# Kernel optimization log

Measured on AMD Instinct MI355X. Metric: run time of the kernel, lower is better.

## Reference

```python
"""Hybrid diffusion / flow-matching backbone: 2 interleaved layers over latent tokens with a context prefix.

Layer i uses token mixer (i mod 2): 0 = differential attention (Diff-Transformer) with 2-D axial rotary
positions on the latent grid; 1 = FNet-style Fourier mixing over 8 channel groups. Every layer is followed
by a dense SwiGLU FFN. Every sub-layer uses sandwich RMSNorm (pre and post) with adaLN shift/scale/gate from
SiLU(c) (latent tokens) or SiLU(c_ctx) (context tokens) through the layer's linear map.
Context tokens share the trunk weights, read only context tokens, carry no position; latent queries attend
in one softmax to all latent keys plus all context keys.

Inputs:  x (BATCH, SEQ, D_MODEL), c (BATCH, D_MODEL), ctx (BATCH, CTX_LEN, D_MODEL), c_ctx (D_MODEL,), weights.
Output:  latent stream (BATCH, SEQ, D_MODEL).
"""
import math
import jax, jax.numpy as jnp
from jax import lax

D_MODEL = 2048
BATCH = 4
SEQ = 4096
DEPTH = 2

GRID_W = 64
CTX_LEN = 256
N_MIXERS = 2
N_ATTN_LAYERS = (DEPTH + N_MIXERS - 1) // N_MIXERS
N_FOURIER_LAYERS = DEPTH // N_MIXERS
HEAD_DIM = 64
VALUE_DIM = 2 * HEAD_DIM
N_HEADS = D_MODEL // VALUE_DIM
Q_WIDTH = N_HEADS * 2 * HEAD_DIM
ATTN_WIDTH = N_HEADS * VALUE_DIM
ATTN_SCALE = HEAD_DIM ** -0.5
Q_BLOCK = 128
ROPE_THETA = 10000.0
ROPE_FREQS = HEAD_DIM // 4
FOURIER_GROUPS = 8
FOURIER_WIDTH = D_MODEL
FOURIER_GROUP_DIM = FOURIER_WIDTH // FOURIER_GROUPS
FFN_HIDDEN = ((8 * D_MODEL // 3 + 255) // 256) * 256
RMS_EPS = 1e-6


def rms_norm(x, g):
    xf = x.astype(jnp.float32)
    y = xf * lax.rsqrt(jnp.mean(xf * xf, axis=-1, keepdims=True) + RMS_EPS)
    return (y * g.astype(jnp.float32)).astype(x.dtype)


def ada_params(cond, w_mod, b_mod):
    m = jax.nn.silu(cond) @ w_mod + b_mod
    return jnp.split(m[..., None, :], 6, axis=-1)


def modulate(h, shift, scale):
    return h * (1.0 + scale) + shift


def axial_rope_tables(n_tokens):
    rows_count = n_tokens // GRID_W
    row = jnp.repeat(jnp.arange(rows_count), GRID_W)
    col = jnp.tile(jnp.arange(GRID_W), rows_count)
    inv_freq = ROPE_THETA ** (-jnp.arange(ROPE_FREQS, dtype=jnp.float32) / ROPE_FREQS)
    ang = jnp.stack([row[:, None] * inv_freq, col[:, None] * inv_freq], axis=1)
    return jnp.cos(ang), jnp.sin(ang)


def apply_axial_rope(x, cos, sin):
    xs = x.reshape(x.shape[:-1] + (2, 2, ROPE_FREQS))
    xa, xb = xs[..., 0, :], xs[..., 1, :]
    c = cos[None, :, None, None].astype(x.dtype)
    s = sin[None, :, None, None].astype(x.dtype)
    out = jnp.stack([xa * c - xb * s, xb * c + xa * s], axis=-2)
    return out.reshape(x.shape)


def diff_attention(h_lat, h_ctx, w_qkv, w_o, lam, subln_g, lambda_init, cos, sin, with_ctx_queries):
    B, N, _ = h_lat.shape
    Lc = h_ctx.shape[1]
    lf = lam.astype(jnp.float32)
    lam_full = jnp.exp(jnp.sum(lf[0] * lf[1])) - jnp.exp(jnp.sum(lf[2] * lf[3])) + lambda_init

    q_l, k_l, v_l = jnp.split(h_lat @ w_qkv, [Q_WIDTH, 2 * Q_WIDTH], axis=-1)
    q_l = apply_axial_rope(q_l.reshape(B, N, N_HEADS, 2, HEAD_DIM), cos, sin)
    k_l = apply_axial_rope(k_l.reshape(B, N, N_HEADS, 2, HEAD_DIM), cos, sin)
    v_l = v_l.reshape(B, N, N_HEADS, VALUE_DIM)
    k_c, v_c = jnp.split(h_ctx @ w_qkv[:, Q_WIDTH:], 2, axis=-1)
    k_c = k_c.reshape(B, Lc, N_HEADS, 2, HEAD_DIM)
    v_c = v_c.reshape(B, Lc, N_HEADS, VALUE_DIM)
    k_all = jnp.concatenate([k_l, k_c], axis=1)
    v_all = jnp.concatenate([v_l, v_c], axis=1)

    def attend(q, k, v):
        s = jnp.einsum('bqhcd,bkhcd->bhcqk', q, k).astype(jnp.float32) * ATTN_SCALE
        p = jax.nn.softmax(s, axis=-1)
        a = (p[:, :, 0] - lam_full * p[:, :, 1]).astype(v.dtype)
        o = jnp.einsum('bhqk,bkhe->bqhe', a, v)
        o = rms_norm(o, subln_g) * (1.0 - lambda_init)
        return o.reshape(o.shape[0], o.shape[1], ATTN_WIDTH)

    n_blocks = N // Q_BLOCK
    q_blocks = q_l.reshape(B, n_blocks, Q_BLOCK, N_HEADS, 2, HEAD_DIM).swapaxes(0, 1)
    o_l = lax.map(lambda qb: attend(qb, k_all, v_all), q_blocks)
    y_l = o_l.swapaxes(0, 1).reshape(B, N, ATTN_WIDTH) @ w_o
    y_c = None
    if with_ctx_queries:
        q_c = (h_ctx @ w_qkv[:, :Q_WIDTH]).reshape(B, Lc, N_HEADS, 2, HEAD_DIM)
        y_c = attend(q_c, k_c, v_c) @ w_o
    return y_l, y_c


def fourier_mix(h, w_in, w_out):
    B, N, _ = h.shape
    u = (h @ w_in).reshape(B, N, FOURIER_GROUPS, FOURIER_GROUP_DIM).astype(jnp.float32)
    f = jnp.fft.fft2(u, axes=(1, 3), norm='ortho').real
    return f.astype(h.dtype).reshape(B, N, FOURIER_WIDTH) @ w_out


def swiglu(h, w_gu, w_down):
    g, u = jnp.split(h @ w_gu, 2, axis=-1)
    return (jax.nn.silu(g) * u) @ w_down


def setup_inputs(seed: int = 0) -> dict:
    key = jax.random.key(seed)
    ks = jax.random.split(key, 16)
    nrm = jax.random.normal
    D = D_MODEL
    return {
        'x': nrm(ks[0], (BATCH, SEQ, D), jnp.float32),
        'c': nrm(ks[1], (BATCH, D), jnp.float32),
        'ctx': nrm(ks[2], (BATCH, CTX_LEN, D), jnp.float32),
        'c_ctx': nrm(ks[3], (D,), jnp.float32),
        'mod_w': nrm(ks[4], (DEPTH, D, 6 * D), jnp.float32) * (0.5 * D ** -0.5),
        'mod_b': 0.01 * nrm(ks[5], (DEPTH, 6 * D), jnp.float32),
        'norm_g': 1.0 + 0.05 * nrm(ks[6], (DEPTH, 4, D), jnp.float32),
        'ffn_w_gu': nrm(ks[7], (DEPTH, D, 2 * FFN_HIDDEN), jnp.float32) * D ** -0.5,
        'ffn_w_down': nrm(ks[8], (DEPTH, FFN_HIDDEN, D), jnp.float32) * FFN_HIDDEN ** -0.5,
        'attn_w_qkv': nrm(ks[9], (N_ATTN_LAYERS, D, 2 * Q_WIDTH + ATTN_WIDTH), jnp.float32) * D ** -0.5,
        'attn_w_o': nrm(ks[10], (N_ATTN_LAYERS, ATTN_WIDTH, D), jnp.float32) * ATTN_WIDTH ** -0.5,
        'attn_lambda': 0.1 * nrm(ks[11], (N_ATTN_LAYERS, 4, HEAD_DIM), jnp.float32),
        'attn_subln_g': 1.0 + 0.05 * nrm(ks[12], (N_ATTN_LAYERS, VALUE_DIM), jnp.float32),
        'four_w_in': nrm(ks[13], (N_FOURIER_LAYERS, D, FOURIER_WIDTH), jnp.float32) * D ** -0.5,
        'four_w_out': nrm(ks[14], (N_FOURIER_LAYERS, FOURIER_WIDTH, D), jnp.float32) * FOURIER_WIDTH ** -0.5,
    }


def reference(x, c, ctx, c_ctx, mod_w, mod_b, norm_g, ffn_w_gu, ffn_w_down, attn_w_qkv, attn_w_o,
              attn_lambda, attn_subln_g, four_w_in, four_w_out):
    n_tokens = x.shape[1]
    cos, sin = axial_rope_tables(n_tokens)
    x_c = ctx
    last_ctx_reader = max(i for i in range(DEPTH) if i % N_MIXERS == 0)
    for i in range(DEPTH):
        j = i // N_MIXERS
        is_attn = (i % N_MIXERS) == 0
        ctx_update = i < last_ctx_reader
        need_h_c = ctx_update or (is_attn and i <= last_ctx_reader)
        g = norm_g[i]
        sh1, sc1, gt1, sh2, sc2, gt2 = ada_params(c, mod_w[i], mod_b[i])
        h_l = modulate(rms_norm(x, g[0]), sh1, sc1)
        if need_h_c:
            csh1, csc1, cgt1, csh2, csc2, cgt2 = ada_params(c_ctx, mod_w[i], mod_b[i])
            h_c = modulate(rms_norm(x_c, g[0]), csh1, csc1)
        if is_attn:
            lambda_init = 0.8 - 0.6 * math.exp(-0.3 * i)
            y_l, y_c = diff_attention(h_l, h_c, attn_w_qkv[j], attn_w_o[j], attn_lambda[j], attn_subln_g[j],
                                      lambda_init, cos, sin, ctx_update)
        else:
            y_l = fourier_mix(h_l, four_w_in[j], four_w_out[j])
            y_c = fourier_mix(h_c, four_w_in[j], four_w_out[j]) if ctx_update else None
        x = x + gt1 * rms_norm(y_l, g[1])
        x = x + gt2 * rms_norm(swiglu(modulate(rms_norm(x, g[2]), sh2, sc2), ffn_w_gu[i], ffn_w_down[i]), g[3])
        if ctx_update:
            x_c = x_c + cgt1 * rms_norm(y_c, g[1])
            x_c = x_c + cgt2 * rms_norm(swiglu(modulate(rms_norm(x_c, g[2]), csh2, csc2), ffn_w_gu[i], ffn_w_down[i]), g[3])
    return x
```

## Files before the change

### kernel.hip

```cpp
#include <hip/hip_runtime.h>
#include <hip/hip_cooperative_groups.h>
#include <cstdio>
#include <cstdint>
namespace cg = cooperative_groups;

#define LAS __attribute__((address_space(3)))
typedef unsigned short bf16_t;
typedef short bf16x8 __attribute__((ext_vector_type(8)));
typedef short s16x4 __attribute__((ext_vector_type(4)));
typedef float f32x4 __attribute__((ext_vector_type(4)));
typedef float f32x2 __attribute__((ext_vector_type(2)));
typedef float f32x16 __attribute__((ext_vector_type(16)));
typedef unsigned u32x4 __attribute__((ext_vector_type(4)));
typedef unsigned u32x2 __attribute__((ext_vector_type(2)));

constexpr int D = 2048, NB = 4, SEQ = 4096, M = NB * SEQ, LC = 256, MC = NB * LC, MT = M + MC;
constexpr int NH = 16, HD = 64, VD = 128, NQKV = 6144, FF = 5632, NGU = 2 * FF, SK = SEQ + LC;
constexpr float RMS_EPS = 1e-6f;
constexpr float QSCALE = 0.125f * 1.4426950408889634f;

constexpr size_t MiB = 1u << 20;
constexpr size_t WS_ADA = 1 * MiB;
constexpr size_t WS_ROPE = 1 * MiB + 768 * 1024;
constexpr size_t WS_D1 = 2 * MiB;
// ... 167 lines not shown
};
struct SchedCols {
    int G, c, nU, ldb;
    __device__ __forceinline__ bool next(int i, Unit& u) const {
        const int L = i * G + c; if (L >= nU) return false;
        size_t z = 0; asm volatile("" : "+s"(z));
        u.pm = 0; u.pn = L; u.aoff = z; u.boff = (size_t)L * BM * ldb * 2; u.coff = 0; return true;
    }
};
struct SchedChan {
    int G, c;
    __device__ __forceinline__ bool next(int i, Unit& u) const {
        const int L = i * G + c; if (L >= 512) return false;
        u.pm = L >> 3; u.pn = L & 7;
        size_t z = 0; asm volatile("" : "+s"(z));
        u.aoff = ((size_t)u.pm * BM * 4096 + u.pn * 512) * 2; u.boff = z; u.coff = (size_t)u.pm * BM * D + u.pn * BM; return true;
    }
};

struct EpiPlain {
    bf16_t* O; int ldc;
    __device__ __forceinline__ void operator()(const f32x4 (&acc)[2][2][4][2], const Unit& u, int wr, int wc, int fr, int fq) const {
        bf16_t* base = O + u.coff + (size_t)(wr * 64 + fr) * ldc + wc * 32 + 8 * fq;
#pragma unroll
        for (int ai = 0; ai < 2; ++ai)
#pragma unroll
            for (int m = 0; m < 4; ++m) { bf16_t* rowp = base + (size_t)(ai * HALF + m * 16) * ldc;
#pragma unroll
                for (int bj = 0; bj < 2; ++bj) { const f32x4 v0 = acc[ai][bj][m][0], v1 = acc[ai][bj][m][1];
                    u32x4 w; w.x = cvt_pk_bf16(v0[0], v0[1]); w.y = cvt_pk_bf16(v0[2], v0[3]); w.z = cvt_pk_bf16(v1[0], v1[1]); w.w = cvt_pk_bf16(v1[2], v1[3]);
                    *(u32x4*)(rowp + bj * HALF) = w; } }
    }
};
struct EpiSwiGLU {
    bf16_t* O;
    __device__ __forceinline__ void operator()(const f32x4 (&acc)[2][2][4][2], const Unit& u, int wr, int wc, int fr, int fq) const {
        bf16_t* base = O + (size_t)(u.pm * BM + wr * 64 + fr) * FF + u.pn * 128 + wc * 32 + 8 * fq;
#pragma unroll
        for (int ai = 0; ai < 2; ++ai)
#pragma unroll
            for (int m = 0; m < 4; ++m) { bf16_t* rowp = base + (size_t)(ai * HALF + m * 16) * FF;
                float o[8];
#pragma unroll
                for (int n = 0; n < 2; ++n)
#pragma unroll
                    for (int j = 0; j < 4; ++j) { const float gv = acc[ai][0][m][n][j], uv = acc[ai][1][m][n][j];
                        o[n * 4 + j] = gv * uv * __builtin_amdgcn_rcpf(1.f + __builtin_amdgcn_exp2f(-1.4426950408889634f * gv)); }
                u32x4 w; w.x = cvt_pk_bf16(o[0], o[1]); w.y = cvt_pk_bf16(o[2], o[3]); w.z = cvt_pk_bf16(o[4], o[5]); w.w = cvt_pk_bf16(o[6], o[7]);
                *(u32x4*)rowp = w; }
    }
};
struct EpiFft1 {
    bf16_t* A2; const f32x2* tw;
    __device__ __forceinline__ void operator()(const f32x4 (&acc)[2][2][4][2], const Unit& u, int wr, int wc, int fr, int fq) const {
#pragma unroll
        for (int bj = 0; bj < 2; ++bj) { const int gcol = u.pn * 8 + 4 * bj + wc, b = gcol >> 11, col = gcol & 2047;
#pragma unroll
            for (int m = 0; m < 4; ++m) { const int k1 = 16 * m + fr; float re[8], im[8];
#pragma unroll
                for (int n = 0; n < 2; ++n)
#pragma unroll
                    for (int j = 0; j < 4; ++j) { const int r = 2 * (8 * fq + 4 * n + j) + wr; const f32x2 t = tw[k1 * r];
                        const float ar = acc[0][bj][m][n][j], ai = acc[1][bj][m][n][j];
                        re[n * 4 + j] = ar * t.x + ai * t.y; im[n * 4 + j] = ai * t.x - ar * t.y; }
                bf16_t* dst = A2 + (((size_t)(b * 32 + (k1 >> 1)) * D + col) * 256) + (k1 & 1) * 128 + wr * 32 + 8 * fq;
                u32x4 w; w.x = cvt_pk_bf16(re[0], re[1]); w.y = cvt_pk_bf16(re[2], re[3]); w.z = cvt_pk_bf16(re[4], re[5]); w.w = cvt_pk_bf16(re[6], re[7]);
                *(u32x4*)dst = w;
                w.x = cvt_pk_bf16(im[0], im[1]); w.y = cvt_pk_bf16(im[2], im[3]); w.z = cvt_pk_bf16(im[4], im[5]); w.w = cvt_pk_bf16(im[6], im[7]);
                *(u32x4*)(dst + 64) = w; } }
    }
};
struct EpiFft2 {
    bf16_t* X;
    __device__ __forceinline__ void operator()(const f32x4 (&acc)[2][2][4][2], const Unit& u, int wr, int wc, int fr, int fq) const {
        const int bk = u.pn >> 3, b = bk >> 5, k1p = bk & 31, gq = u.pn & 7;
#pragma unroll
        for (int ai = 0; ai < 2; ++ai)
#pragma unroll
            for (int m = 0; m < 4; ++m) { const int k2 = 16 * m + fr, tok = b * SEQ + 2 * k1p + ai + 64 * k2;
                bf16_t* rowp = X + (size_t)tok * 4096 + gq * 512 + wr * 256 + wc * 32 + 8 * fq;
#pragma unroll
                for (int bj = 0; bj < 2; ++bj) { const f32x4 v0 = acc[ai][bj][m][0], v1 = acc[ai][bj][m][1];
                    u32x4 w; w.x = cvt_pk_bf16(v0[0], v0[1]); w.y = cvt_pk_bf16(v0[2], v0[3]); w.z = cvt_pk_bf16(v1[0], v1[1]); w.w = cvt_pk_bf16(v1[2], v1[3]);
                    *(u32x4*)(rowp + bj * HALF) = w; } }
    }
};
struct EpiQKV {
    bf16_t *Q, *K, *V; const float* rope;
    __device__ __forceinline__ void operator()(const f32x4 (&acc)[2][2][4][2], const Unit& u, int wr, int wc, int fr, int fq) const {
        const int sec = u.pn >> 3, h0 = (u.pn & 7) * 2;
        const bool latent = u.pm < 64;
        const int b = latent ? (u.pm >> 4) : (u.pm - 64);
        const int tok0 = (latent ? (u.pm & 15) * 256 : SEQ) + wr * 64 + fr;
        const int cm = wc >> 1, axis = wc & 1;
#pragma unroll
        for (int ai = 0; ai < 2; ++ai)
#pragma unroll
            for (int m = 0; m < 4; ++m) {
                const int tok = tok0 + ai * HALF + m * 16;
                f32x4 c4 = {1.f, 1.f, 1.f, 1.f}, s4 = {0.f, 0.f, 0.f, 0.f};
                if (sec < 2 && latent) { const int pos = axis ? (tok & 63) : (tok >> 6); c4 = *(const f32x4*)(rope + pos * 16 + 4 * fq); s4 = *(const f32x4*)(rope + 1024 + pos * 16 + 4 * fq); }
#pragma unroll
                for (int bj = 0; bj < 2; ++bj) {
                    const int h = h0 + bj;
                    f32x4 v0 = acc[ai][bj][m][0], v1 = acc[ai][bj][m][1];
                    bf16_t* dst;
                    if (sec < 2) {
                        const f32x4 a = v0 * c4 - v1 * s4, bb = v1 * c4 + v0 * s4; v0 = a; v1 = bb;
                        if (sec == 0) { v0 = v0 * QSCALE; v1 = v1 * QSCALE; dst = Q + ((size_t)(((b * NH + h) * 2 + cm) * SEQ + tok)) * HD + axis * 32 + 8 * fq; }
                        else dst = K + ((size_t)(((b * NH + h) * 2 + cm) * SK + tok)) * HD + axis * 32 + 8 * fq;
                    } else dst = V + ((size_t)((b * NH + h) * SK + tok)) * VD + wc * 32 + 8 * fq;
                    u32x4 w; w.x = cvt_pk_bf16(v0[0], v0[1]); w.y = cvt_pk_bf16(v0[2], v0[3]); w.z = cvt_pk_bf16(v1[0], v1[1]); w.w = cvt_pk_bf16(v1[2], v1[3]);
                    *(u32x4*)dst = w;
                }
            }
    }
};
}

namespace att {
constexpr int NT = SK / 64;
constexpr int PD = 3, NS = PD + 1;
constexpr int KSL = 16384, VSL = 16384;
constexpr int KR = 0, VR = NS * KSL;
constexpr int XCH = 0, OST = 65536, SUBG = 132 * 1024, LAMO = SUBG + 512;
static_assert(VR + NS * VSL <= SUBG, "attention rings overlap the constants");
constexpr float THR = 8.f;
__device__ __forceinline__ float xmax(float v) { auto rr = __builtin_amdgcn_permlane32_swap(__float_as_uint(v), __float_as_uint(v), false, false); return fmaxf(__uint_as_float(rr[0]), __uint_as_float(rr[1])); }
__device__ __forceinline__ float xsum(float v) { auto rr = __builtin_amdgcn_permlane32_swap(__float_as_uint(v), __float_as_uint(v), false, false); return __uint_as_float(rr[0]) + __uint_as_float(rr[1]); }
#define MX3(a, b, c) __builtin_fmaxf(__builtin_fmaxf((a), (b)), (c))

__device__ __forceinline__ void attn_unit(int b, int h, int qb, const bf16_t* Q, const bf16_t* K, const bf16_t* V, bf16_t* O, LAS unsigned char* lds) {
    int tid = threadIdx.x; asm volatile("" : "+v"(tid));
    const int lane = tid & 63, r32 = lane & 31, hi = lane >> 5; const int wid = __builtin_amdgcn_readfirstlane(tid >> 6);
    const int cm = wid >> 2, wq = wid & 3;
    const bf16_t* Qp = Q + ((size_t)(((b * NH + h) * 2 + cm) * SEQ + qb * 128 + wq * 32 + r32)) * HD + hi * 8;
    const int kkey = tid >> 3;
    const bf16_t* K0g = K + ((size_t)((b * NH + h) * 2) * SK) * HD + (size_t)kkey * HD + (((tid & 7) ^ ((kkey >> 1) & 7)) * 8);
    const bf16_t* K1g = K0g + (size_t)SK * HD;
    const bf16_t* Vg0 = V + (size_t)((b * NH + h) * SK) * VD + (size_t)((((tid >> 6) & 3) * 16) + ((tid >> 2) & 15)) * VD + (tid >> 8) * 32 + (tid & 3) * 8;
    const bf16_t* Vg1 = Vg0 + 64;
    const unsigned wbase = (unsigned)wid * 1024u;
    const unsigned lds_base = (unsigned)(size_t)lds;
    const int toff = (qb * 17) % NT;
#define GLDS16(gsrc, ldsoff) do { unsigned keep_; const unsigned dst_ = (unsigned)__builtin_amdgcn_readfirstlane((int)(lds_base + (ldsoff))); \
        asm volatile("s_mov_b32 %0, m0\n\ts_mov_b32 m0, %2\n\ts_nop 0\n\tglobal_load_lds_dwordx4 %1, off\n\ts_mov_b32 m0, %0" : "=&s"(keep_) : "v"(gsrc), "s"(dst_) : "memory"); } while (0)
#define ATT_TILE(t) ({ int tt_ = (t) + toff; if (tt_ >= NT) tt_ -= NT; if (tt_ >= NT) tt_ -= NT; tt_; })
#define ATT_DMAK(t, sl) do { const size_t ko_ = (size_t)ATT_TILE(t) * 64 * HD; \
        GLDS16(K0g + ko_, KR + (sl) * KSL + wbase); GLDS16(K1g + ko_, KR + (sl) * KSL + 8192 + wbase); } while (0)
#define ATT_DMAV(t, sl) do { const size_t vo_ = (size_t)ATT_TILE(t) * 64 * VD; \
        GLDS16(Vg0 + vo_, VR + (sl) * VSL + wbase); GLDS16(Vg1 + vo_, VR + (sl) * VSL + 8192 + wbase); } while (0)
#define ATT_WAITBAR(N) do { asm volatile("s_waitcnt vmcnt(%0)" :: "n"(N) : "memory"); __builtin_amdgcn_s_barrier(); } while (0)
    static_assert(PD == 3, "the DMA schedule below is written for PD = 3 (4-slot rings)");
    ATT_DMAK(0, 0); ATT_DMAK(1, 1); ATT_DMAV(0, 0); ATT_DMAK(2, 2); ATT_DMAV(1, 1); ATT_DMAK(3, 3); ATT_DMAV(2, 2);
    bf16x8 qr[4];
#pragma unroll
    for (int d0 = 0; d0 < 4; ++d0) qr[d0] = *(const bf16x8*)(Qp + d0 * 16);
    f32x16 o[4];
#pragma unroll
    for (int e = 0; e < 4; ++e) o[e] = (f32x16){};
    float mrun, lsum = 0.f;
    int kro4[4];
#pragma unroll
    for (int d0 = 0; d0 < 4; ++d0) kro4[d0] = cm * 8192 + r32 * 128 + (((2 * d0 + hi) ^ ((r32 >> 1) & 7)) * 16);
    const int vro = VR + ((lane >> 4) & 1) * 32 + (lane & 3) * 8 + (4 * hi + ((lane & 15) >> 2)) * 64;
#define ATT_QK(P0, P1, so) do { P0 = (f32x16){}; P1 = (f32x16){}; _Pragma("unroll") for (int d0 = 0; d0 < 4; ++d0) { \
        const bf16x8 k0_ = *(const LAS bf16x8*)(lds + (so) + kro4[d0]); const bf16x8 k1_ = *(const LAS bf16x8*)(lds + (so) + kro4[d0] + 4096); \
        P0 = __builtin_amdgcn_mfma_f32_32x32x16_bf16(k0_, qr[d0], P0, 0, 0, 0); P1 = __builtin_amdgcn_mfma_f32_32x32x16_bf16(k1_, qr[d0], P1, 0, 0, 0); } } while (0)
    f32x16 pA0, pA1, pB0, pB1;
    ATT_WAITBAR(12);
    ATT_QK(pA0, pA1, KR);
    { float a_ = -1e30f;
#pragma unroll
      for (int j = 0; j < 16; ++j) a_ = MX3(a_, pA0[j], pA1[j]);
      mrun = xmax(a_);
#pragma unroll
      for (int j = 0; j < 16; ++j) { pA0[j] = __builtin_amdgcn_exp2f(pA0[j] - mrun); pA1[j] = __builtin_amdgcn_exp2f(pA1[j] - mrun); } }
    asm volatile("s_waitcnt lgkmcnt(0)" ::: "memory"); __builtin_amdgcn_s_barrier();
    ATT_DMAK(4, 0);
    ATT_WAITBAR(8);
    bf16x8 kf[8];
#pragma unroll
    for (int d0 = 0; d0 < 4; ++d0) { kf[2 * d0] = *(const LAS bf16x8*)(lds + KR + 1 * KSL + kro4[d0]); kf[2 * d0 + 1] = *(const LAS bf16x8*)(lds + KR + 1 * KSL + kro4[d0] + 4096); }
    asm volatile("s_waitcnt lgkmcnt(0)" ::: "memory"); __builtin_amdgcn_s_barrier();
    int sl0 = 0, sl1 = 1;
#define SBAR() __builtin_amdgcn_sched_barrier(0)
#define VTR(ks, eb, half) __builtin_bit_cast(s16x4, __builtin_amdgcn_ds_read_tr16_b64_v4i16((LAS s16x4*)(lds + sl0 * VSL + vro + (eb) * 4096 + (ks) * 1024 + (half) * 512)))
#define ATT_STEP(P0, P1, N0, N1, t) do { \
        ATT_DMAK((t) + 5, sl1); ATT_DMAV((t) + 3, (sl0 == 0 ? NS - 1 : sl0 - 1)); \
        const int sl2_ = (sl1 == NS - 1) ? 0 : sl1 + 1; \
        s16x4 vl_[4][4], vh_[4][4]; \
        _Pragma("unroll") for (int eb = 0; eb < 4; ++eb) { vl_[0][eb] = VTR(0, eb, 0); vh_[0][eb] = VTR(0, eb, 1); } \
        SBAR(); \
        N0 = (f32x16){}; N1 = (f32x16){}; \
        float ls_ = 0.f; unsigned w0_[8], w1_[8]; \
        _Pragma("unroll") for (int i = 0; i < 8; ++i) { \
            if ((i & 1) == 0) N0 = __builtin_amdgcn_mfma_f32_32x32x16_bf16(kf[i], qr[i >> 1], N0, 0, 0, 0); \
            else              N1 = __builtin_amdgcn_mfma_f32_32x32x16_bf16(kf[i], qr[i >> 1], N1, 0, 0, 0); \
            ls_ += (P0[2 * i] + P0[2 * i + 1]) + (P1[2 * i] + P1[2 * i + 1]); \
            w0_[i] = cvt_pk_bf16(P0[2 * i], P0[2 * i + 1]); w1_[i] = cvt_pk_bf16(P1[2 * i], P1[2 * i + 1]); \
            SBAR(); } \
        lsum += ls_; \
        bf16x8 pa_[4]; \
        pa_[0] = __builtin_bit_cast(bf16x8, (u32x4){w0_[0], w0_[1], w0_[2], w0_[3]}); pa_[1] = __builtin_bit_cast(bf16x8, (u32x4){w0_[4], w0_[5], w0_[6], w0_[7]}); \
        pa_[2] = __builtin_bit_cast(bf16x8, (u32x4){w1_[0], w1_[1], w1_[2], w1_[3]}); pa_[3] = __builtin_bit_cast(bf16x8, (u32x4){w1_[4], w1_[5], w1_[6], w1_[7]}); \
        float al_ = 1.f; bool resc_ = false; float mxn_ = -1e30f; \
        _Pragma("unroll") for (int ks = 0; ks < 4; ++ks) { \
            _Pragma("unroll") for (int eb = 0; eb < 4; ++eb) { \
                const bf16x8 vf_ = (bf16x8){vl_[ks][eb][0], vl_[ks][eb][1], vl_[ks][eb][2], vl_[ks][eb][3], vh_[ks][eb][0], vh_[ks][eb][1], vh_[ks][eb][2], vh_[ks][eb][3]}; \
                o[eb] = __builtin_amdgcn_mfma_f32_32x32x16_bf16(vf_, pa_[ks], o[eb], 0, 0, 0); \
                if (ks < 3) { vl_[ks + 1][eb] = VTR(ks + 1, eb, 0); vh_[ks + 1][eb] = VTR(ks + 1, eb, 1); } \
                if (ks == 0) { _Pragma("unroll") for (int j = 0; j < 4; ++j) mxn_ = MX3(mxn_, N0[eb * 4 + j], N1[eb * 4 + j]); } \
                if (ks == 1 || ks == 3) { const int i_ = (ks >> 1) * 4 + eb; \
                    N0[2 * i_] = __builtin_amdgcn_exp2f(N0[2 * i_] - mrun); N0[2 * i_ + 1] = __builtin_amdgcn_exp2f(N0[2 * i_ + 1] - mrun); \
                    N1[2 * i_] = __builtin_amdgcn_exp2f(N1[2 * i_] - mrun); N1[2 * i_ + 1] = __builtin_amdgcn_exp2f(N1[2 * i_ + 1] - mrun); } \
                if (ks == 2) { kf[2 * eb] = *(const LAS bf16x8*)(lds + KR + sl2_ * KSL + kro4[eb]); kf[2 * eb + 1] = *(const LAS bf16x8*)(lds + KR + sl2_ * KSL + kro4[eb] + 4096); } \
                SBAR(); } \
            if (ks == 0) { mxn_ = xmax(mxn_); \
                if ((t) + 1 < NT && __any(mxn_ > mrun + THR)) { const float mn_ = fmaxf(mrun, mxn_); al_ = __builtin_amdgcn_exp2f(mrun - mn_); mrun = mn_; lsum *= al_; resc_ = true; } \
                SBAR(); } } \
        if (resc_) { _Pragma("unroll") for (int e = 0; e < 4; ++e) _Pragma("unroll") for (int i = 0; i < 16; ++i) o[e][i] *= al_; } \
        SBAR(); \
        asm volatile("s_waitcnt vmcnt(8) lgkmcnt(0)" ::: "memory"); __builtin_amdgcn_s_barrier(); \
        SBAR(); \
        sl0 = sl1; sl1 = sl2_; \
    } while (0)
    for (int t = 0; t < NT; t += 2) {
        ATT_STEP(pA0, pA1, pB0, pB1, t);
        ATT_STEP(pB0, pB1, pA0, pA1, t + 1);
    }
    asm volatile("s_waitcnt vmcnt(0)" ::: "memory"); __builtin_amdgcn_s_barrier();
#undef SBAR
#undef VTR
#undef ATT_STEP
#undef ATT_QK
#undef ATT_DMAK
#undef ATT_TILE
#undef GLDS16
#undef ATT_DMAV
#undef ATT_WAITBAR
    const float linv = 1.f / xsum(lsum);
    LAS float* xch = (LAS float*)(lds + XCH) + wq * 64 * 64 + lane;
    if (cm == 1) {
#pragma unroll
        for (int e = 0; e < 4; ++e)
#pragma unroll
            for (int i = 0; i < 16; ++i) xch[(e * 16 + i) * 64] = o[e][i] * linv;
    }
    __syncthreads();
    if (cm == 0) {
        const float lam = *(const LAS float*)(lds + LAMO);
        float ss = 0.f;
#pragma unroll
        for (int e = 0; e < 4; ++e)
#pragma unroll
            for (int i = 0; i < 16; ++i) { const float v = o[e][i] * linv - lam * xch[(e * 16 + i) * 64]; o[e][i] = v; ss += v * v; }
        ss = xsum(ss);
        const float rn = __builtin_amdgcn_rsqf(ss * (1.f / VD) + RMS_EPS);
        const LAS float* sg = (const LAS float*)(lds + SUBG);
        LAS unsigned char* stg = lds + OST + wq * (32 * 272);
#pragma unroll
        for (int e = 0; e < 4; ++e)
#pragma unroll
            for (int i4 = 0; i4 < 4; ++i4) { const int e0 = 32 * e + 8 * i4 + 4 * hi;
                const f32x4 g4 = *(const LAS f32x4*)(sg + e0);
                u32x2 w; w.x = cvt_pk_bf16(o[e][4 * i4] * rn * g4[0], o[e][4 * i4 + 1] * rn * g4[1]); w.y = cvt_pk_bf16(o[e][4 * i4 + 2] * rn * g4[2], o[e][4 * i4 + 3] * rn * g4[3]);
                *(LAS u32x2*)(stg + r32 * 272 + e0 * 2) = w; }
        asm volatile("s_waitcnt lgkmcnt(0)" ::: "memory");
        bf16_t* Ow = O + ((size_t)(b * SEQ + qb * 128 + wq * 32)) * D + h * VD;
#pragma unroll
        for (int it = 0; it < 8; ++it) { const int id = it * 64 + lane, row = id >> 4, ch = id & 15;
            const u32x4 v = *(const LAS u32x4*)(stg + row * 272 + ch * 16);
            *(u32x4*)(Ow + (size_t)row * D + ch * 8) = v; }
    }
    __syncthreads();
}
}

#define XB_TMO      128
#define XB_XCNT(j)  (256  + 64 * (j))
#define XB_XSUB(j)  (1280 + 64 * (j))
#define XB_XGEN(j)  (2304 + 64 * (j))
#define XB_TOP      3328
#define XB_TOPGEN   3392
#define XCD_BAR_WORDS 3456
#define XB_SPIN_CAP (1u << 20)
__device__ __forceinline__ unsigned xb_ld(unsigned* p)              { return __hip_atomic_load(p, __ATOMIC_RELAXED, __HIP_MEMORY_SCOPE_AGENT); }
__device__ __forceinline__ unsigned xb_add(unsigned* p, unsigned v) { return __hip_atomic_fetch_add(p, v, __ATOMIC_RELAXED, __HIP_MEMORY_SCOPE_AGENT); }
__device__ __forceinline__ unsigned xb_xcc_id() { return (unsigned)__builtin_amdgcn_s_getreg((3 << 11) | 20) & 0xFu; }
#define XB_SPIN(cond, bar) do { unsigned _sp = 0; while (cond) { __builtin_amdgcn_s_sleep(1); \
    if ((++_sp & 255u) == 0u) { if (xb_ld(&(bar)[XB_TMO])) break; if (_sp > XB_SPIN_CAP) { atomicAdd(&(bar)[XB_TMO], 1u); break; } } } } while (0)
__device__ __forceinline__ void xcd_barrier_complete(unsigned* bar, unsigned x, unsigned& nloc, unsigned& nx) {
    const unsigned G = gridDim.x;
    unsigned sum, cnt, mine, sp = 0u;
    for (;;) {
        sum = 0u; cnt = 0u; mine = 0u;
#pragma unroll
        for (unsigned j = 0; j < 16; ++j) { const unsigned c = xb_ld(&bar[XB_XCNT(j)]); sum += c; cnt += (c > 0u) ? 1u : 0u; mine = (j == x) ? c : mine; }
        if (sum == G) break;
        __builtin_amdgcn_s_sleep(1);
        if ((++sp & 255u) == 0u) { if (xb_ld(&bar[XB_TMO])) break; if (sp > XB_SPIN_CAP) { atomicAdd(&bar[XB_TMO], 1u); break; } }
    }
    nloc = mine > 0u ? mine : 1u; nx = cnt > 0u ? cnt : 1u;
}
__device__ __forceinline__ void xcd_barrier(unsigned* bar, volatile LAS unsigned* st) {
    asm volatile("s_waitcnt vmcnt(0)" ::: "memory");
    __syncthreads();
    if (threadIdx.x == 0) {
        const unsigned x = xb_xcc_id();
        __builtin_amdgcn_s_waitcnt(0);
        unsigned nloc = st[0], nx = st[1];
        if (nloc == 0u) { xcd_barrier_complete(bar, x, nloc, nx); st[0] = nloc; st[1] = nx; }
        const unsigned old = xb_add(&bar[XB_XSUB(x)], 1u);
        const unsigned gen = old / nloc;
        if (old + 1u == (gen + 1u) * nloc) {
            __builtin_amdgcn_fence(__ATOMIC_RELEASE, "agent");
            asm volatile("s_waitcnt vmcnt(0)" ::: "memory");
            const unsigned og = xb_add(&bar[XB_TOP], 1u);
            const unsigned tg = og / nx;
            if (og + 1u == (tg + 1u) * nx) xb_add(&bar[XB_TOPGEN], 1u);
            else XB_SPIN(xb_ld(&bar[XB_TOPGEN]) == tg, bar);
            __builtin_amdgcn_fence(__ATOMIC_ACQUIRE, "agent");
            xb_add(&bar[XB_XGEN(x)], 1u);
            asm volatile("s_waitcnt vmcnt(0)" ::: "memory");
        } else {
            XB_SPIN(xb_ld(&bar[XB_XGEN(x)]) == gen, bar);
            __builtin_amdgcn_fence(__ATOMIC_ACQUIRE, "agent");
            asm volatile("s_waitcnt vmcnt(0)" ::: "memory");
        }
    }
    __syncthreads();
}
constexpr int LDS_BARST = 140 * 1024;

#ifndef PH_MASK
#define PH_MASK 0xFFFFFFu
#endif
#ifndef REP_ATT
#define REP_ATT 1
#endif
#ifndef REP_GU
#define REP_GU 1
#endif
#ifndef REP_SYNC
#define REP_SYNC 0
#endif
#ifndef REP_ROW
#define REP_ROW 1
#endif
#ifndef REP_P0
#define REP_P0 1
#endif
#define PH(k) if constexpr ((PH_MASK >> (k)) & 1u)
struct Args {
    const float *x, *c, *ctx, *c_ctx, *mod_w, *mod_b, *norm_g, *w_gu, *w_dn, *w_qkv, *w_o, *lam, *subg, *w_in, *w_out;
    float* out; unsigned char* ws;
};

__device__ __forceinline__ void transpose_item(const float* W, int K, int Nsrc, int Ndst, bf16_t* WT, int mode, LAS float* scr, int item, int lane) {
    const int nblk = Ndst / 32, kb = item / nblk, nb = item % nblk, k0 = 64 * kb, n0 = 32 * nb, i = lane & 31;
    int src;
    if (mode == 1 && n0 < 4096) src = n0 + ((i >> 2) & 1) * 16 + ((i >> 3) & 3) * 4 + (i & 3);
    else if (mode == 2) { const int tile = n0 >> 8, r0 = n0 & 255; src = (r0 < 128 ? tile * 128 + r0 : FF + tile * 128 + r0 - 128) + i; }
    else src = n0 + i;
#pragma unroll 8
    for (int q = 0; q < 32; ++q) { const int kk = 2 * q + (lane >> 5); scr[kk * 33 + i] = W[(size_t)(k0 + kk) * Nsrc + src]; }
    asm volatile("s_waitcnt lgkmcnt(0)" ::: "memory");
    const int c = lane & 7;
#pragma unroll
    for (int j = 0; j < 4; ++j) { const int n = (lane >> 3) + 8 * j; const LAS float* s = scr + (8 * c) * 33 + n;
        u32x4 o; o.x = cvt_pk_bf16(s[0 * 33], s[1 * 33]); o.y = cvt_pk_bf16(s[2 * 33], s[3 * 33]); o.z = cvt_pk_bf16(s[4 * 33], s[5 * 33]); o.w = cvt_pk_bf16(s[6 * 33], s[7 * 33]);
        *(u32x4*)(WT + (size_t)(n0 + n) * K + k0 + 8 * c) = o; }
    asm volatile("s_waitcnt lgkmcnt(0)" ::: "memory");
}

__device__ __forceinline__ void row_op(int lane, const bf16_t* y, const float* xin, const float* gate, const float* gy, float* xout,
                                       const float* gh, const float* sh, const float* sc, bf16_t* hb) {
    asm volatile("" : "+v"(lane));
    f32x4 v[8];
#pragma unroll
    for (int j = 0; j < 8; ++j) v[j] = *(const f32x4*)(xin + j * 256 + lane * 4);
    if (y) {
        u32x2 yw[8]; float ss = 0.f;
// ... 252 lines not shown
```

Baseline: 4.285 ms.

## Batch attention K/V DMA per tile pair and fold max subtraction into MFMA accumulator

The attention inner loop now issues its K/V global-to-LDS loads for two tiles at once and waits and barriers only once per pair of steps, instead of once per step. The running-max subtraction is folded into the QK MFMA by seeding the accumulator with -max, which removes a subtract before each exp2. When the max is rescaled, the already-computed scores are adjusted to match. The waves handling the second differential map also get a raised s_setprio. Fewer barriers and VALU ops are traded for deeper outstanding DMA and more complex slot bookkeeping, which risks ring-slot hazards.

Measured after the change: 4.193 ms. -2.2%, faster.

```diff
diff --git a/kernel.hip b/kernel.hip
--- a/kernel.hip
+++ b/kernel.hip
@@ -343,7 +343,7 @@
         GLDS16(Vg0 + vo_, VR + (sl) * VSL + wbase); GLDS16(Vg1 + vo_, VR + (sl) * VSL + 8192 + wbase); } while (0)
 #define ATT_WAITBAR(N) do { asm volatile("s_waitcnt vmcnt(%0)" :: "n"(N) : "memory"); __builtin_amdgcn_s_barrier(); } while (0)
     static_assert(PD == 3, "the DMA schedule below is written for PD = 3 (4-slot rings)");
-    ATT_DMAK(0, 0); ATT_DMAK(1, 1); ATT_DMAV(0, 0); ATT_DMAK(2, 2); ATT_DMAV(1, 1); ATT_DMAK(3, 3); ATT_DMAV(2, 2);
+    ATT_DMAK(0, 0); ATT_DMAK(1, 1); ATT_DMAK(2, 2); ATT_DMAK(3, 3); ATT_DMAV(0, 0); ATT_DMAV(1, 1);
     bf16x8 qr[4];
 #pragma unroll
     for (int d0 = 0; d0 < 4; ++d0) qr[d0] = *(const bf16x8*)(Qp + d0 * 16);
@@ -359,7 +359,7 @@
         const bf16x8 k0_ = *(const LAS bf16x8*)(lds + (so) + kro4[d0]); const bf16x8 k1_ = *(const LAS bf16x8*)(lds + (so) + kro4[d0] + 4096); \
         P0 = __builtin_amdgcn_mfma_f32_32x32x16_bf16(k0_, qr[d0], P0, 0, 0, 0); P1 = __builtin_amdgcn_mfma_f32_32x32x16_bf16(k1_, qr[d0], P1, 0, 0, 0); } } while (0)
     f32x16 pA0, pA1, pB0, pB1;
-    ATT_WAITBAR(12);
+    ATT_WAITBAR(10);
     ATT_QK(pA0, pA1, KR);
     { float a_ = -1e30f;
 #pragma unroll
@@ -367,9 +367,10 @@
       mrun = xmax(a_);
 #pragma unroll
       for (int j = 0; j < 16; ++j) { pA0[j] = __builtin_amdgcn_exp2f(pA0[j] - mrun); pA1[j] = __builtin_amdgcn_exp2f(pA1[j] - mrun); } }
-    asm volatile("s_waitcnt lgkmcnt(0)" ::: "memory"); __builtin_amdgcn_s_barrier();
-    ATT_DMAK(4, 0);
-    ATT_WAITBAR(8);
+    f32x16 negm;
+#pragma unroll
+    for (int j = 0; j < 16; ++j) negm[j] = -mrun;
+    ATT_WAITBAR(0);
     bf16x8 kf[8];
 #pragma unroll
     for (int d0 = 0; d0 < 4; ++d0) { kf[2 * d0] = *(const LAS bf16x8*)(lds + KR + 1 * KSL + kro4[d0]); kf[2 * d0 + 1] = *(const LAS bf16x8*)(lds + KR + 1 * KSL + kro4[d0] + 4096); }
@@ -377,17 +378,18 @@
     int sl0 = 0, sl1 = 1;
 #define SBAR() __builtin_amdgcn_sched_barrier(0)
 #define VTR(ks, eb, half) __builtin_bit_cast(s16x4, __builtin_amdgcn_ds_read_tr16_b64_v4i16((LAS s16x4*)(lds + sl0 * VSL + vro + (eb) * 4096 + (ks) * 1024 + (half) * 512)))
-#define ATT_STEP(P0, P1, N0, N1, t) do { \
-        ATT_DMAK((t) + 5, sl1); ATT_DMAV((t) + 3, (sl0 == 0 ? NS - 1 : sl0 - 1)); \
+#define ATT_STEP(P0, P1, N0, N1, t, FIRST) do { \
+        if (FIRST) { ATT_DMAK((t) + 4, sl0); ATT_DMAK((t) + 5, sl1); ATT_DMAV((t) + 2, (sl1 == NS - 1 ? 0 : sl1 + 1)); ATT_DMAV((t) + 3, (sl0 == 0 ? NS - 1 : sl0 - 1)); } \
         const int sl2_ = (sl1 == NS - 1) ? 0 : sl1 + 1; \
         s16x4 vl_[4][4], vh_[4][4]; \
         _Pragma("unroll") for (int eb = 0; eb < 4; ++eb) { vl_[0][eb] = VTR(0, eb, 0); vh_[0][eb] = VTR(0, eb, 1); } \
         SBAR(); \
-        N0 = (f32x16){}; N1 = (f32x16){}; \
         float ls_ = 0.f; unsigned w0_[8], w1_[8]; \
         _Pragma("unroll") for (int i = 0; i < 8; ++i) { \
-            if ((i & 1) == 0) N0 = __builtin_amdgcn_mfma_f32_32x32x16_bf16(kf[i], qr[i >> 1], N0, 0, 0, 0); \
-            else              N1 = __builtin_amdgcn_mfma_f32_32x32x16_bf16(kf[i], qr[i >> 1], N1, 0, 0, 0); \
+            if (i == 0)            N0 = __builtin_amdgcn_mfma_f32_32x32x16_bf16(kf[i], qr[i >> 1], negm, 0, 0, 0); \
+            else if (i == 1)       N1 = __builtin_amdgcn_mfma_f32_32x32x16_bf16(kf[i], qr[i >> 1], negm, 0, 0, 0); \
+            else if ((i & 1) == 0) N0 = __builtin_amdgcn_mfma_f32_32x32x16_bf16(kf[i], qr[i >> 1], N0, 0, 0, 0); \
+            else                   N1 = __builtin_amdgcn_mfma_f32_32x32x16_bf16(kf[i], qr[i >> 1], N1, 0, 0, 0); \
             ls_ += (P0[2 * i] + P0[2 * i + 1]) + (P1[2 * i] + P1[2 * i + 1]); \
             w0_[i] = cvt_pk_bf16(P0[2 * i], P0[2 * i + 1]); w1_[i] = cvt_pk_bf16(P1[2 * i], P1[2 * i + 1]); \
             SBAR(); } \
@@ -403,23 +405,26 @@
                 if (ks < 3) { vl_[ks + 1][eb] = VTR(ks + 1, eb, 0); vh_[ks + 1][eb] = VTR(ks + 1, eb, 1); } \
                 if (ks == 0) { _Pragma("unroll") for (int j = 0; j < 4; ++j) mxn_ = MX3(mxn_, N0[eb * 4 + j], N1[eb * 4 + j]); } \
                 if (ks == 1 || ks == 3) { const int i_ = (ks >> 1) * 4 + eb; \
-                    N0[2 * i_] = __builtin_amdgcn_exp2f(N0[2 * i_] - mrun); N0[2 * i_ + 1] = __builtin_amdgcn_exp2f(N0[2 * i_ + 1] - mrun); \
-                    N1[2 * i_] = __builtin_amdgcn_exp2f(N1[2 * i_] - mrun); N1[2 * i_ + 1] = __builtin_amdgcn_exp2f(N1[2 * i_ + 1] - mrun); } \
+                    N0[2 * i_] = __builtin_amdgcn_exp2f(N0[2 * i_]); N0[2 * i_ + 1] = __builtin_amdgcn_exp2f(N0[2 * i_ + 1]); \
+                    N1[2 * i_] = __builtin_amdgcn_exp2f(N1[2 * i_]); N1[2 * i_ + 1] = __builtin_amdgcn_exp2f(N1[2 * i_ + 1]); } \
                 if (ks == 2) { kf[2 * eb] = *(const LAS bf16x8*)(lds + KR + sl2_ * KSL + kro4[eb]); kf[2 * eb + 1] = *(const LAS bf16x8*)(lds + KR + sl2_ * KSL + kro4[eb] + 4096); } \
                 SBAR(); } \
             if (ks == 0) { mxn_ = xmax(mxn_); \
-                if ((t) + 1 < NT && __any(mxn_ > mrun + THR)) { const float mn_ = fmaxf(mrun, mxn_); al_ = __builtin_amdgcn_exp2f(mrun - mn_); mrun = mn_; lsum *= al_; resc_ = true; } \
+                if ((t) + 1 < NT && __any(mxn_ > THR)) { const float dl_ = fmaxf(mxn_, 0.f); al_ = __builtin_amdgcn_exp2f(-dl_); mrun += dl_; lsum *= al_; resc_ = true; \
+                    _Pragma("unroll") for (int j = 0; j < 16; ++j) { N0[j] -= dl_; N1[j] -= dl_; negm[j] = -mrun; } } \
                 SBAR(); } } \
         if (resc_) { _Pragma("unroll") for (int e = 0; e < 4; ++e) _Pragma("unroll") for (int i = 0; i < 16; ++i) o[e][i] *= al_; } \
         SBAR(); \
-        asm volatile("s_waitcnt vmcnt(8) lgkmcnt(0)" ::: "memory"); __builtin_amdgcn_s_barrier(); \
+        if (!(FIRST)) { asm volatile("s_waitcnt vmcnt(0) lgkmcnt(0)" ::: "memory"); __builtin_amdgcn_s_barrier(); } \
         SBAR(); \
         sl0 = sl1; sl1 = sl2_; \
     } while (0)
+    if (cm == 1) __builtin_amdgcn_s_setprio(1);
     for (int t = 0; t < NT; t += 2) {
-        ATT_STEP(pA0, pA1, pB0, pB1, t);
-        ATT_STEP(pB0, pB1, pA0, pA1, t + 1);
-    }
+        ATT_STEP(pA0, pA1, pB0, pB1, t, true);
+        ATT_STEP(pB0, pB1, pA0, pA1, t + 1, false);
+    }
+    __builtin_amdgcn_s_setprio(0);
     asm volatile("s_waitcnt vmcnt(0)" ::: "memory"); __builtin_amdgcn_s_barrier();
 #undef SBAR
 #undef VTR
```
